# Kernel optimization log

Measured on AMD Instinct MI355X. Metric: run time of the kernel, lower is better.

The kernel has to match this reference:

```python
import jax, jax.numpy as jnp
from jax import lax
import numpy as np

D_MODEL = 2048
BATCH = 2
SEQ = 4096
DEPTH = 1

CTX_LEN = 256
GRID_W = 64
D_MIX = D_MODEL
D_LRU = D_MIX // 2
LRU_BLOCKS = 8
LRU_BS = D_LRU // LRU_BLOCKS
CONV_W = 4
LRU_C = 8.0
D_MV = D_MIX - D_LRU
M_HEADS = 8
M_DV = D_MV // M_HEADS
M_DK = M_DV // 2
D_MQK = M_HEADS * M_DK
CHUNK = 128
D_FF = ((8 * D_MODEL // 3 + 255) // 256) * 256
N_MOD = 9
EPS = 1e-6
HALF = 0.5
IN_WIDTHS = (D_LRU, D_LRU, D_MQK, D_MQK, D_MV, D_MV, 4 * M_HEADS)
D_IN = sum(IN_WIDTHS)
SPLITS = [int(s) for s in np.cumsum(IN_WIDTHS)[:-1]]


def rmsnorm(x, g):
    xf = x.astype(jnp.float32)
    y = xf * lax.rsqrt(jnp.mean(xf * xf, axis=-1, keepdims=True) + EPS)
    return (y * g.astype(jnp.float32)).astype(x.dtype)


def modulate(h, shift, scale):
    return h * (1 + scale) + shift


def swiglu(h, w_up, w_down):
    gate, up = jnp.split(h @ w_up, 2, axis=-1)
    return (jax.nn.silu(gate) * up) @ w_down


def centred_conv(x, w, b):
    T = x.shape[1]
    lo = CONV_W // 2
    xp = jnp.pad(x, ((0, 0), (lo, CONV_W - 1 - lo), (0, 0)))
    return b + sum(xp[:, k:k + T] * w[k] for k in range(CONV_W))


def linear_scan(a, bx, h0):
    bx = bx.at[:, 0].add(a[:, 0] * h0)

    def combine(l, r):
        al, bl = l
        ar, br = r
        return al * ar, ar * bl + br

    _, h = lax.associative_scan(combine, (a, bx), axis=1)
    return h


def rglru_dir(xc, w_r, b_r, w_i, b_i, lam, h0):
    B, T, _ = xc.shape
    xb = xc.reshape(B, T, LRU_BLOCKS, LRU_BS)
    r = jax.nn.sigmoid(jnp.einsum('btnc,ncd->btnd', xb, w_r).reshape(B, T, D_LRU) + b_r)
    i = jax.nn.sigmoid(jnp.einsum('btnc,ncd->btnd', xb, w_i).reshape(B, T, D_LRU) + b_i)
    log_a = -LRU_C * r * jax.nn.softplus(-lam.astype(jnp.float32))
    a = jnp.exp(log_a)
    mult = jnp.sqrt(-jnp.expm1(2.0 * log_a))
    return linear_scan(a, mult * i * xc, h0)


def rglru_bidir(u_lat, u_ctx, conv_w, conv_b, w_r, b_r, w_i, b_i, lam):
    f32 = jnp.float32
    xl = centred_conv(u_lat.astype(f32), conv_w, conv_b)
    xc = centred_conv(u_ctx.astype(f32), conv_w, conv_b)
    z = jnp.zeros((xc.shape[0], D_LRU), f32)

    def run(d, seq, h0):
        return rglru_dir(seq, w_r[d], b_r[d], w_i[d], b_i[d], lam[d], h0)

    hc_f = run(0, xc, z)
    hl_f = run(0, xl, hc_f[:, -1])
    hc_b = run(1, xc[:, ::-1], z)
    hl_b = run(1, xl[:, ::-1], hc_b[:, -1])
    return hl_f + hl_b[:, ::-1], hc_f + hc_b[:, ::-1]


def mlstm_dir(q, k, v, ig, fg, state0):
    B, H, T, DK = q.shape
    DV = v.shape[-1]
    nc = T // CHUNK

    def chunks(t):
        t = t.reshape((B, H, nc, CHUNK) + t.shape[3:])
        return jnp.moveaxis(t, 2, 0)

    log_f = jax.nn.log_sigmoid(fg)
    lower = jnp.tril(jnp.ones((CHUNK, CHUNK), dtype=bool))

    def step(state, xs):
        C, n, m = state
        qc, kc, vc, ic, lfc = xs
        bcum = jnp.cumsum(lfc, axis=-1)
        dmat = bcum[..., :, None] - bcum[..., None, :] + ic[..., None, :]
        dmat = jnp.where(lower, dmat, -jnp.inf)
        inter = bcum + m[..., None]
        m_row = jnp.maximum(inter, jnp.max(dmat, axis=-1))
        w = jnp.einsum('bhtk,bhsk->bhts', qc, kc) * jnp.exp(dmat - m_row[..., None])
        s_inter = jnp.exp(inter - m_row)
        num = s_inter[..., None] * jnp.einsum('bhvk,bhtk->bhtv', C, qc) + jnp.einsum('bhts,bhsv->bhtv', w, vc)
        den = s_inter * jnp.einsum('bhk,bhtk->bht', n, qc) + jnp.sum(w, axis=-1)
        h = num / jnp.maximum(jnp.abs(den), jnp.exp(-m_row))[..., None]
        b_last = bcum[..., -1]
        g = b_last[..., None] - bcum + ic
        m_new = jnp.maximum(b_last + m, jnp.max(g, axis=-1))
        decay = jnp.exp(b_last + m - m_new)
        wg = jnp.exp(g - m_new[..., None])
        C_new = decay[..., None, None] * C + jnp.einsum('bhs,bhsv,bhsk->bhvk', wg, vc, kc)
        n_new = decay[..., None] * n + jnp.einsum('bhs,bhsk->bhk', wg, kc)
        return (C_new, n_new, m_new), h

    state, hs = lax.scan(step, state0, (chunks(q), chunks(k), chunks(v), chunks(ig), chunks(log_f)))
    h = jnp.moveaxis(hs, 0, 2).reshape(B, H, T, DV)
    return h, state


def mlstm_prep(q, k, v, gt):
    f32 = jnp.float32
    B, T, _ = q.shape

    def heads(t, d):
        return t.astype(f32).reshape(B, T, M_HEADS, d).transpose(0, 2, 1, 3)

    gates = gt.astype(f32).reshape(B, T, 4, M_HEADS).transpose(2, 0, 3, 1)
    return heads(q, M_DK), heads(k, M_DK) * (M_DK ** -0.5), heads(v, M_DV), gates


def mlstm_bidir(lat, ctx_in):
    ql, kl, vl, gl = lat
    qc, kc, vc, gc = ctx_in
    B = qc.shape[0]
    f32 = jnp.float32
    zero = (jnp.zeros((B, M_HEADS, M_DV, M_DK), f32), jnp.zeros((B, M_HEADS, M_DK), f32),
            jnp.zeros((B, M_HEADS), f32))

    def fl(t):
        return jnp.flip(t, axis=2)

    hc_f, st_f = mlstm_dir(qc, kc, vc, gc[0], gc[1], zero)
    hl_f, _ = mlstm_dir(ql, kl, vl, gl[0], gl[1], st_f)
    hc_b, st_b = mlstm_dir(fl(qc), fl(kc), fl(vc), jnp.flip(gc[2], -1), jnp.flip(gc[3], -1), zero)
    hl_b, _ = mlstm_dir(fl(ql), fl(kl), fl(vl), jnp.flip(gl[2], -1), jnp.flip(gl[3], -1), st_b)
    return hl_f + fl(hl_b), hc_f + fl(hc_b)


def mlstm_headnorm(hh, gain):
    B, H, T, DV = hh.shape
    hh = hh * lax.rsqrt(jnp.mean(hh * hh, axis=-1, keepdims=True) + EPS)
    return hh.transpose(0, 2, 1, 3).reshape(B, T, H * DV) * gain.astype(jnp.float32)


def to_colmajor(t, rows):
    B, T, F = t.shape
    return t.reshape(B, rows, GRID_W, F).transpose(0, 2, 1, 3).reshape(B, T, F)


def from_colmajor(t, rows):
    B, T, F = t.shape
    return t.reshape(B, GRID_W, rows, F).transpose(0, 2, 1, 3).reshape(B, T, F)


def token_mix(h, hc, rows, is_last, w_in, b_mgate, lru_conv_w, lru_conv_b, lru_w_r, lru_b_r,
              lru_w_i, lru_b_i, lru_lam, mlstm_norm, w_out):
    lx, lg, q, k, v, o, gt = jnp.split(h @ w_in, SPLITS, axis=-1)
    lxc, lgc, qc, kc, vc, oc, gtc = jnp.split(hc @ w_in, SPLITS, axis=-1)
    f32 = jnp.float32
    rl, rc = rglru_bidir(lx, lxc, lru_conv_w, lru_conv_b, lru_w_r, lru_b_r, lru_w_i, lru_b_i, lru_lam)
    lru_lat = jax.nn.gelu(lg.astype(f32)) * rl
    cm = lambda t: to_colmajor(t, rows)
    ml, mc = mlstm_bidir(mlstm_prep(cm(q), cm(k), cm(v), cm(gt) + b_mgate),
                         mlstm_prep(qc, kc, vc, gtc + b_mgate))
    mls_lat = from_colmajor(mlstm_headnorm(ml, mlstm_norm), rows) * jax.nn.sigmoid(o.astype(f32))
    y = jnp.concatenate([lru_lat, mls_lat], axis=-1).astype(h.dtype) @ w_out
    if is_last:
        return y, None
    lru_c = jax.nn.gelu(lgc.astype(f32)) * rc
    mls_c = mlstm_headnorm(mc, mlstm_norm) * jax.nn.sigmoid(oc.astype(f32))
    yc = jnp.concatenate([lru_c, mls_c], axis=-1).astype(hc.dtype) @ w_out
    return y, yc


def layer(x, ctx, mod, mod_c, rows, is_last, ffn1_norm, ffn1_w_up, ffn1_w_down, mix_norm, w_in,
          b_mgate, lru_conv_w, lru_conv_b, lru_w_r, lru_b_r, lru_w_i, lru_b_i, lru_lam, mlstm_norm,
          w_out, ffn2_norm, ffn2_w_up, ffn2_w_down):
    sh1, sc1, g1, sh2, sc2, g2, sh3, sc3, g3 = jnp.split(mod, N_MOD, axis=-1)
    csh1, csc1, cg1, csh2, csc2, cg2, csh3, csc3, cg3 = jnp.split(mod_c, N_MOD, axis=-1)
    x = x + HALF * g1 * swiglu(modulate(rmsnorm(x, ffn1_norm), sh1, sc1), ffn1_w_up, ffn1_w_down)
    ctx = ctx + HALF * cg1 * swiglu(modulate(rmsnorm(ctx, ffn1_norm), csh1, csc1), ffn1_w_up, ffn1_w_down)
    h = modulate(rmsnorm(x, mix_norm), sh2, sc2)
    hc = modulate(rmsnorm(ctx, mix_norm), csh2, csc2)
    y, yc = token_mix(h, hc, rows, is_last, w_in, b_mgate, lru_conv_w, lru_conv_b, lru_w_r, lru_b_r,
                      lru_w_i, lru_b_i, lru_lam, mlstm_norm, w_out)
    x = x + g2 * y
    x = x + HALF * g3 * swiglu(modulate(rmsnorm(x, ffn2_norm), sh3, sc3), ffn2_w_up, ffn2_w_down)
    if not is_last:
        ctx = ctx + cg2 * yc
        ctx = ctx + HALF * cg3 * swiglu(modulate(rmsnorm(ctx, ffn2_norm), csh3, csc3), ffn2_w_up, ffn2_w_down)
    return x, ctx


def setup_inputs(seed: int = 0) -> dict:
    key = jax.random.key(seed)
    ks = jax.random.split(key, 32)
    f32 = jnp.float32

    def nrm(k, shape, s):
        return jax.random.normal(k, shape, f32) * s

    x = nrm(ks[0], (BATCH, SEQ, D_MODEL), 1.0)
    c = nrm(ks[1], (BATCH, D_MODEL), 1.0)
    ctx = nrm(ks[2], (BATCH, CTX_LEN, D_MODEL), 1.0)
    c_ctx = nrm(ks[3], (D_MODEL,), 1.0)
    ada_w = nrm(ks[4], (DEPTH, D_MODEL, N_MOD * D_MODEL), 0.5 * D_MODEL ** -0.5)
    ada_b = nrm(ks[5], (DEPTH, N_MOD * D_MODEL), 0.01)
    ffn1_norm = 1.0 + nrm(ks[6], (DEPTH, D_MODEL), 0.01)
    ffn1_w_up = nrm(ks[7], (DEPTH, D_MODEL, 2 * D_FF), D_MODEL ** -0.5)
    ffn1_w_down = nrm(ks[8], (DEPTH, D_FF, D_MODEL), D_FF ** -0.5)
    mix_norm = 1.0 + nrm(ks[9], (DEPTH, D_MODEL), 0.01)
    w_in = nrm(ks[10], (DEPTH, D_MODEL, D_IN), D_MODEL ** -0.5)
    f_off = jnp.stack([jnp.zeros((M_HEADS,), f32), jnp.linspace(3.0, 6.0, M_HEADS, dtype=f32)])
    b_mgate = (nrm(ks[11], (DEPTH, 2, 2, M_HEADS), 0.1) + f_off).reshape(DEPTH, 4 * M_HEADS)
    lru_conv_w = nrm(ks[12], (DEPTH, CONV_W, D_LRU), CONV_W ** -0.5)
    lru_conv_b = nrm(ks[13], (DEPTH, D_LRU), 0.01)
    lru_w_r = nrm(ks[14], (DEPTH, 2, LRU_BLOCKS, LRU_BS, LRU_BS), LRU_BS ** -0.5)
    lru_b_r = nrm(ks[15], (DEPTH, 2, D_LRU), 0.01)
    lru_w_i = nrm(ks[16], (DEPTH, 2, LRU_BLOCKS, LRU_BS, LRU_BS), LRU_BS ** -0.5)
    lru_b_i = nrm(ks[17], (DEPTH, 2, D_LRU), 0.01)
    a0 = jax.random.uniform(ks[18], (DEPTH, 2, D_LRU), f32, minval=0.9, maxval=0.999)
    lru_lam = jnp.log(a0) - jnp.log1p(-a0)
    mlstm_norm = 1.0 + nrm(ks[19], (DEPTH, D_MV), 0.01)
    w_out = nrm(ks[20], (DEPTH, D_MIX, D_MODEL), D_MIX ** -0.5)
    ffn2_norm = 1.0 + nrm(ks[21], (DEPTH, D_MODEL), 0.01)
    ffn2_w_up = nrm(ks[22], (DEPTH, D_MODEL, 2 * D_FF), D_MODEL ** -0.5)
# ... rest of the reference not shown
```

## Files before the change

kernel.hip:

```cpp
#include <hip/hip_runtime.h>
#include <hip/hip_cooperative_groups.h>
#include <cstdio>
#include <cstdint>
namespace cg = cooperative_groups;
#define STAGE 99
#define PROBE 0
namespace pg8 {
#define PG8_LAS __attribute__((address_space(3)))
typedef unsigned short bf16_t;
typedef short bf16x8 __attribute__((ext_vector_type(8)));
typedef float f32x4 __attribute__((ext_vector_type(4)));
typedef unsigned u32x4 __attribute__((ext_vector_type(4)));
constexpr int BM = 256, BK = 64, HALF = 128, HTB = HALF * BK * 2  , STAGE_BYTES = 8 * HTB, NXCD = 8, WGM = 8;

__host__ __device__ __forceinline__ int lds_byte(int r, int c) { const int st = (r >> 4) * 2 + (c >> 5), rr = r & 15, cc = c & 31, ob = rr * 64 + cc * 2; return st * 1024 + (ob ^ (((ob >> 9) & 1) << 5)); }
__host__ __device__ __forceinline__ void stage_rc(int b, int& R, int& C) { const int st = b / 1024, sb = b % 1024, swz = sb ^ (((sb >> 9) & 1) << 5); R = (st >> 1) * 16 + swz / 64; C = (st & 1) * 32 + (swz % 64) / 2; }
__host__ __device__ __forceinline__ int perm32(int rho) { const int n = rho >> 4, i = rho & 15; return 8 * (i >> 2) + 4 * n + (i & 3); }

struct Unit { int pm, pn, k0; };
struct Gemm { const bf16_t* A; const bf16_t* Bt; int M, N, K, ld; };

struct StaticOrder {
    int nM, nN, nwg, G, c;
    __host__ __device__ void init(int M, int N, int G_, int c_) { nM = M / BM; nN = N / BM; nwg = nM * nN; G = G_; c = c_; }
// ... 148 lines not shown
#define XCD_BAR_WORDS 3456
#define XB_SPIN_CAP (1u << 18)

__device__ __forceinline__ unsigned xb_ld(unsigned* p)              { return __hip_atomic_load(p, __ATOMIC_RELAXED, __HIP_MEMORY_SCOPE_AGENT); }
__device__ __forceinline__ unsigned xb_add(unsigned* p, unsigned v) { return __hip_atomic_fetch_add(p, v, __ATOMIC_RELAXED, __HIP_MEMORY_SCOPE_AGENT); }
__device__ __forceinline__ unsigned xb_xcc_id() { return (unsigned)__builtin_amdgcn_s_getreg((3 << 11) | 20) & 0xFu; }
#define XB_SPIN(cond, bar) do { unsigned _sp = 0; while (cond) { __builtin_amdgcn_s_sleep(1); \
    if ((++_sp & 255u) == 0u) { if (xb_ld(&(bar)[XB_TMO])) break; if (_sp > XB_SPIN_CAP) { atomicAdd(&(bar)[XB_TMO], 1u); break; } } } } while (0)

struct XcdBarrier {
    unsigned* bar; unsigned x;
    volatile LAS unsigned* st;
};

__device__ __forceinline__ XcdBarrier xcd_barrier_post(unsigned* bar, volatile LAS unsigned* st) {
    XcdBarrier b; b.bar = bar; b.x = xb_xcc_id(); b.st = st;
    if (threadIdx.x == 0) (void)xb_add(&bar[XB_XCNT(b.x)], 1u);
    return b;
}
__device__ __forceinline__ void xcd_barrier_complete(unsigned* bar, unsigned x, unsigned& nloc, unsigned& nx) {
    const unsigned G = gridDim.x * gridDim.y * gridDim.z;
    unsigned sum, cnt, mine, sp = 0u;
    for (;;) {
        sum = 0u; cnt = 0u; mine = 0u;
#pragma unroll
        for (unsigned j = 0; j < 16; ++j) { const unsigned c = xb_ld(&bar[XB_XCNT(j)]); sum += c; cnt += (c > 0u) ? 1u : 0u; mine = (j == x) ? c : mine; }
        if (sum == G) break;
        __builtin_amdgcn_s_sleep(1);
        if ((++sp & 255u) == 0u) { if (xb_ld(&bar[XB_TMO])) break; if (sp > XB_SPIN_CAP) { atomicAdd(&bar[XB_TMO], 1u); break; } }
    }
    nloc = mine > 0u ? mine : 1u; nx = cnt > 0u ? cnt : 1u;
}

__device__ __forceinline__ void xcd_barrier(const XcdBarrier& b) {
    asm volatile("s_waitcnt vmcnt(0)" ::: "memory");
    __syncthreads();
    if (threadIdx.x == 0) {
        unsigned* bar = b.bar;
        __builtin_amdgcn_s_waitcnt(0);
        unsigned nloc = b.st[0], nx = b.st[1];
        if (nloc == 0u) { xcd_barrier_complete(bar, b.x, nloc, nx); b.st[0] = nloc; b.st[1] = nx; }
        const unsigned old = xb_add(&bar[XB_XSUB(b.x)], 1u);
        const unsigned gen = old / nloc;
        if (old + 1u == (gen + 1u) * nloc) {
            __builtin_amdgcn_fence(__ATOMIC_RELEASE, "agent");
            asm volatile("s_waitcnt vmcnt(0)" ::: "memory");
            const unsigned og = xb_add(&bar[XB_TOP], 1u);
            const unsigned tg = og / nx;
            if (og + 1u == (tg + 1u) * nx) xb_add(&bar[XB_TOPGEN], 1u);
            else XB_SPIN(xb_ld(&bar[XB_TOPGEN]) == tg, bar);
            __builtin_amdgcn_fence(__ATOMIC_ACQUIRE, "agent");
            xb_add(&bar[XB_XGEN(b.x)], 1u);
            asm volatile("s_waitcnt vmcnt(0)" ::: "memory");
        } else {
            XB_SPIN(xb_ld(&bar[XB_XGEN(b.x)]) == gen, bar);
            __builtin_amdgcn_fence(__ATOMIC_ACQUIRE, "agent");
            asm volatile("s_waitcnt vmcnt(0)" ::: "memory");
        }
    }
    __syncthreads();
}
using pg8::bf16_t; using pg8::bf16x8; using pg8::f32x4; using pg8::u32x4;

constexpr int NTHR = 512, LDS_BYTES = 147456;
constexpr int D = 2048, SEQ = 4096, BATCH = 2, CTXL = 256, DFF = 5632, DIN = 5152, DINP = 5376;
constexpr int ML = BATCH * SEQ, MC = BATCH * CTXL, MT = ML + MC;
constexpr int NMOD = 9 * D;
constexpr float EPS = 1e-6f;
constexpr int PC_LX = 0, PC_LG = 1024, PC_Q = 2048, PC_K = 2560, PC_V = 3072, PC_O = 4096, PC_GT = 5120;
constexpr size_t MiB = 1u << 20;
constexpr size_t WS_MOD = 0, WS_WG = 1 * MiB, WS_WUP1 = 2 * MiB, WS_WDN1 = 46 * MiB, WS_WIN = 68 * MiB, WS_WOUT = 89 * MiB, WS_WUP2 = 97 * MiB, WS_WDN2 = 141 * MiB,
    WS_XN = 163 * MiB, WS_ACT = 197 * MiB  , WS_X = 291 * MiB, WS_G = 359 * MiB, WS_HL = 361 * MiB, WS_AC = 393 * MiB,
    WS_CSUM = 425 * MiB, WS_CARRY = 428 * MiB, WS_CST = 429 * MiB, WS_MSC = 464 * MiB, WS_YA = 465 * MiB, WS_CPREV = 497 * MiB, WS_END = 530 * MiB;
constexpr int CSTE = 8256;

struct Args { const float* in[25]; float* out; unsigned char* ws; int never, pad; };
constexpr size_t WS_BAR = WS_MOD + 512 * 1024;

__device__ __forceinline__ unsigned pk2(float lo, float hi) { return pg8::cvt_pk_bf16(lo, hi); }
__device__ __forceinline__ unsigned short f2bf(float f) { return (unsigned short)(pg8::cvt_pk_bf16(f, 0.f) & 0xffffu); }
__device__ __forceinline__ float bflo(unsigned w) { return __uint_as_float(w << 16); }
__device__ __forceinline__ float bfhi(unsigned w) { return __uint_as_float(w & 0xffff0000u); }
__device__ __forceinline__ float bf2f(unsigned short h) { return __uint_as_float((unsigned)h << 16); }
__device__ __forceinline__ float sigmoidf_(float x) { return 1.0f / (1.0f + __expf(-x)); }
__device__ __forceinline__ float siluf_(float x) { return x / (1.0f + __expf(-x)); }
__device__ __forceinline__ float logsigmoidf_(float x) { return fminf(x, 0.f) - log1pf(__expf(-fabsf(x))); }
__device__ __forceinline__ float gelu_tanhf_(float x) { const float u = 0.7978845608028654f * (x + 0.044715f * x * x * x); return 0.5f * x * (1.0f + tanhf(u)); }
__device__ __forceinline__ float wave_sum(float v) {
#pragma unroll
    for (int o = 1; o < 64; o <<= 1) v += __shfl_xor(v, o);
    return v;
}
__device__ __forceinline__ float wave_max(float v) {
#pragma unroll
    for (int o = 1; o < 64; o <<= 1) v = fmaxf(v, __shfl_xor(v, o));
    return v;
}
__device__ __forceinline__ float wave_incl_sum(float v, int lane) {
#pragma unroll
    for (int o = 1; o < 64; o <<= 1) { const float t = __shfl_up(v, o); if (lane >= o) v += t; }
    return v;
}
__device__ __forceinline__ float wave_incl_max(float v, int lane) {
#pragma unroll
    for (int o = 1; o < 64; o <<= 1) { const float t = __shfl_up(v, o); if (lane >= o) v = fmaxf(v, t); }
    return v;
}
__device__ __forceinline__ bf16x8 pack8(const float* p) {
    const f32x4 a = *(const f32x4*)p, b = *(const f32x4*)(p + 4);
    u32x4 w; w.x = pk2(a.x, a.y); w.y = pk2(a.z, a.w); w.z = pk2(b.x, b.y); w.w = pk2(b.z, b.w);
    return __builtin_bit_cast(bf16x8, w);
}
#define MFMA16(a, b, c) __builtin_amdgcn_mfma_f32_16x16x32_bf16((a), (b), (c), 0, 0, 0)

struct EpiSwiglu {
    static constexpr bool PERM = true, AFTER_DRAIN = false;
    bf16_t* O; int ldc;
    __device__ __forceinline__ void operator()(const f32x4 (&acc)[2][2][4][2], const pg8::Unit& u, int wr, int wc, int fr, int fq) const {
        const int row0 = u.pm * 256 + wr * 64 + fr, col0 = u.pn * 128 + wc * 32 + 8 * fq;
#pragma unroll
        for (int ai = 0; ai < 2; ++ai)
#pragma unroll
            for (int m = 0; m < 4; ++m) {
                bf16_t* rowp = O + (size_t)(row0 + ai * 128 + m * 16) * ldc + col0;
                const f32x4 g0 = acc[ai][0][m][0], g1 = acc[ai][0][m][1], u0 = acc[ai][1][m][0], u1 = acc[ai][1][m][1];
                u32x4 w;
                w.x = pk2(siluf_(g0[0]) * u0[0], siluf_(g0[1]) * u0[1]); w.y = pk2(siluf_(g0[2]) * u0[2], siluf_(g0[3]) * u0[3]);
                w.z = pk2(siluf_(g1[0]) * u1[0], siluf_(g1[1]) * u1[1]); w.w = pk2(siluf_(g1[2]) * u1[2], siluf_(g1[3]) * u1[3]);
                *(u32x4*)rowp = w;
            }
    }
};
struct EpiResid {
    static constexpr bool PERM = false, AFTER_DRAIN = false;
    const float* baseL; const float* baseC; float* out; const float* mod; int goff; float scale; float* part;
    __device__ __forceinline__ void operator()(const f32x4 (&acc)[2][2][4][2], const pg8::Unit& u, int wr, int wc, int fr, int fq) const {
        const int rowt = u.pm * 256; const int mr = rowt < ML ? (rowt >> 12) : 2;
        const float* bp = rowt < ML ? baseL : baseC - (size_t)ML * D;
        const float* gp = mod + (size_t)mr * NMOD + goff;
        const int col0 = u.pn * 256 + wc * 32 + 4 * fq;
        const bool isp = part != nullptr;
        float* op = isp ? part + (size_t)(u.k0 >> 9) * ((size_t)MC * D) - (size_t)ML * D : out;
#pragma unroll
        for (int bj = 0; bj < 2; ++bj)
#pragma unroll
            for (int n = 0; n < 2; ++n) {
                const int c = col0 + bj * 128 + n * 16;
                f32x4 gv = *(const f32x4*)(gp + c) * scale;
                if (isp) gv = (f32x4){1.f, 1.f, 1.f, 1.f};
#pragma unroll
                for (int ai = 0; ai < 2; ++ai)
#pragma unroll
                    for (int m = 0; m < 4; ++m) {
                        const size_t off = (size_t)(rowt + ai * 128 + wr * 64 + m * 16 + fr) * D + c;
                        f32x4 bs = {0.f, 0.f, 0.f, 0.f};
                        if (!isp) bs = *(const f32x4*)(bp + off);
                        *(f32x4*)(op + off) = bs + gv * acc[ai][bj][m][n];
                    }
                asm volatile("" ::: "memory");
            }
    }
};
struct EpiInProj {
    static constexpr bool PERM = true, AFTER_DRAIN = false;
    bf16_t* P; float* G; const float* bm;
    __device__ __forceinline__ void operator()(const f32x4 (&acc)[2][2][4][2], const pg8::Unit& u, int wr, int wc, int fr, int fq) const {
        const int row0 = u.pm * 256 + wr * 64 + fr, col0 = u.pn * 256 + wc * 32 + 8 * fq;
        const bool gates = (u.pn == PC_GT / 256) && (wc == 0);
#pragma unroll
        for (int ai = 0; ai < 2; ++ai)
// ... 129 lines not shown
                for (int sp = 0; sp < NSPLIT; ++sp) ps += ((const f32x4*)(part + (size_t)sp * ((size_t)MC * D) + (size_t)(m - ML) * D))[lane + 64 * j];
                v[j] += ((const f32x4*)pgate)[lane + 64 * j] * 0.5f * ps; }
        }
#pragma unroll
        for (int j = 0; j < 8; ++j) s += (v[j].x * v[j].x + v[j].y * v[j].y) + (v[j].z * v[j].z + v[j].w * v[j].w);
        const float r = 1.0f / sqrtf(wave_sum(s) * (1.0f / D) + EPS);
        unsigned long long* o8 = (unsigned long long*)(XN + (size_t)m * D) + lane;
#pragma unroll
        for (int j = 0; j < 8; ++j) {
            const f32x4 g = ((const f32x4*)gnorm)[lane + 64 * j], shv = ((const f32x4*)sh)[lane + 64 * j], scv = ((const f32x4*)scl)[lane + 64 * j];
            const f32x4 y = (v[j] * r * g) * (scv + 1.0f) + shv;
            o8[64 * j] = (unsigned long long)pk2(y.x, y.y) | ((unsigned long long)pk2(y.z, y.w) << 32);
        }
    }
}
__device__ __forceinline__ void final_norm_rows(const float* X, const float* gnorm, float* out, int gw, int NGW, int lane) {
    for (int m = gw; m < ML; m += NGW) {
        const f32x4* xr = (const f32x4*)(X + (size_t)m * D) + lane;
        f32x4 v[8]; float s = 0.f;
#pragma unroll
        for (int j = 0; j < 8; ++j) { v[j] = xr[64 * j]; s += (v[j].x * v[j].x + v[j].y * v[j].y) + (v[j].z * v[j].z + v[j].w * v[j].w); }
        const float r = 1.0f / sqrtf(wave_sum(s) * (1.0f / D) + EPS);
        f32x4* o = (f32x4*)(out + (size_t)m * D) + lane;
#pragma unroll
        for (int j = 0; j < 8; ++j) { const f32x4 g = ((const f32x4*)gnorm)[lane + 64 * j]; o[64 * j] = v[j] * r * g; }
    }
}

__device__ __forceinline__ void lru_local_item(unsigned char* lds, int item, const Args& a, int tid, int lane, int wave) {
    const bf16_t* P = (const bf16_t*)(a.ws + WS_ACT);
    const bf16_t* WG = (const bf16_t*)(a.ws + WS_WG);
    bf16_t* HL = (bf16_t*)(a.ws + WS_HL); bf16_t* AC = (bf16_t*)(a.ws + WS_AC);
    float* CSUM = (float*)(a.ws + WS_CSUM);
    float* XC = (float*)lds;
    float* LA = (float*)(lds + 33792);
    float* LB = (float*)(lds + 67584);
    float* SEG = (float*)(lds + 101376);
    const int n = item & 7, sc = item >> 3;
    int b, ck, rowbase, seqlen, chunkidx; bool islat;
    if (sc < 128) { b = sc >> 6; ck = sc & 63; rowbase = b * SEQ; seqlen = SEQ; islat = true; chunkidx = 4 + ck; }
    else { const int s2 = sc - 128; b = s2 >> 2; ck = s2 & 3; rowbase = ML + b * CTXL; seqlen = CTXL; islat = false; chunkidx = ck; }
    const int t0 = ck * 64;
    {
        const int tok = tid >> 3, c8 = tid & 7, ch0 = n * 128 + c8 * 16;
        float accv[16];
#pragma unroll
        for (int i = 0; i < 16; i += 4) { const f32x4 bb = *(const f32x4*)(a.in[13] + ch0 + i); accv[i] = bb.x; accv[i + 1] = bb.y; accv[i + 2] = bb.z; accv[i + 3] = bb.w; }
#pragma unroll
        for (int k = 0; k < 4; ++k) {
            const int t = t0 + tok + k - 2;
            if (t >= 0 && t < seqlen) {
                const u32x4* src = (const u32x4*)(P + (size_t)(rowbase + t) * DINP + PC_LX + ch0);
                const u32x4 x0 = src[0], x1 = src[1];
                const float* cw = a.in[12] + k * 1024 + ch0;
                const unsigned xw[8] = {x0.x, x0.y, x0.z, x0.w, x1.x, x1.y, x1.z, x1.w};
#pragma unroll
                for (int i = 0; i < 8; ++i) { accv[2 * i] += cw[2 * i] * bflo(xw[i]); accv[2 * i + 1] += cw[2 * i + 1] * bfhi(xw[i]); }
            }
        }
#pragma unroll
        for (int i = 0; i < 16; i += 4) *(f32x4*)(XC + tok * 132 + c8 * 16 + i) = (f32x4){accv[i], accv[i + 1], accv[i + 2], accv[i + 3]};
    }
    __syncthreads();
    const int fr = lane & 15, fq = lane >> 4;
#pragma unroll 1
    for (int d = 0; d < 2; ++d) {
        {
            const int col = 16 * wave + fr, ch = n * 128 + col;
            const bf16_t* wg = WG + (size_t)((n * 2 + d) * 2) * 16384 + (size_t)col * 128 + fq * 8;
            bf16x8 Br[4], Bi[4];
#pragma unroll
            for (int ks = 0; ks < 4; ++ks) { Br[ks] = *(const bf16x8*)(wg + ks * 32); Bi[ks] = *(const bf16x8*)(wg + 16384 + ks * 32); }
            const float brv = a.in[15][d * 1024 + ch], biv = a.in[17][d * 1024 + ch];
            const float sp = log1pf(__expf(-a.in[18][d * 1024 + ch]));
#pragma unroll
            for (int m = 0; m < 4; ++m) {
                f32x4 ar = {0.f, 0.f, 0.f, 0.f}, ai = {0.f, 0.f, 0.f, 0.f};
#pragma unroll
                for (int ks = 0; ks < 4; ++ks) { const bf16x8 A = pack8(XC + (16 * m + fr) * 132 + ks * 32 + fq * 8); ar = MFMA16(A, Br[ks], ar); ai = MFMA16(A, Bi[ks], ai); }
#pragma unroll
                for (int j = 0; j < 4; ++j) {
                    const int tok = 16 * m + 4 * fq + j;
                    const float r = sigmoidf_(ar[j] + brv), ii = sigmoidf_(ai[j] + biv);
                    const float la = -8.0f * r * sp, av = __expf(la), mult = sqrtf(fmaxf(-expm1f(2.0f * la), 0.f));
                    LA[tok * 132 + col] = av; LB[tok * 132 + col] = mult * ii * XC[tok * 132 + col];
                }
            }
        }
        __syncthreads();
        {
            const int seg = tid >> 7, ch = tid & 127;
            float hl[16], Al[16]; float h = 0.f, A = 1.f;
#pragma unroll
            for (int qi = 0; qi < 16; ++qi) { const int q = seg * 16 + qi, tok = d ? 63 - q : q; const float av = LA[tok * 132 + ch], bx = LB[tok * 132 + ch]; h = av * h + bx; A *= av; hl[qi] = h; Al[qi] = A; }
            SEG[(seg * 128 + ch) * 2] = A; SEG[(seg * 128 + ch) * 2 + 1] = h;
            __syncthreads();
            float carry = 0.f, Ap = 1.f;
#pragma unroll
            for (int s = 0; s < 3; ++s) if (s < seg) { const float As = SEG[(s * 128 + ch) * 2], hs = SEG[(s * 128 + ch) * 2 + 1]; carry = As * carry + hs; Ap *= As; }
            float Hlast = 0.f, Alast = 0.f;
#pragma unroll
            for (int qi = 0; qi < 16; ++qi) {
                const int q = seg * 16 + qi, tok = d ? 63 - q : q;
                const float H = hl[qi] + Al[qi] * carry, Ac = Al[qi] * Ap; Hlast = H; Alast = Ac;
                if (islat) { const size_t o = ((size_t)d * ML + rowbase + t0 + tok) * 1024 + n * 128 + ch; HL[o] = f2bf(H); AC[o] = f2bf(Ac); }
            }
            if (seg == 3) { const size_t o = ((size_t)((d * 2 + b) * 68 + chunkidx) * 2) * 1024 + n * 128 + ch; CSUM[o] = Alast; CSUM[o + 1024] = Hlast; }
        }
        __syncthreads();
    }
}

__device__ __forceinline__ void lru_carry(const Args& a, int gtid, int nthr) {
    const float* __restrict__ CSUM = (const float*)(a.ws + WS_CSUM);
    float* __restrict__ CARRY = (float*)(a.ws + WS_CARRY);
    for (int idx = gtid; idx < 4096; idx += nthr) {
        const int ch = idx & 1023, b = (idx >> 10) & 1, d = idx >> 11;
        const float* base = CSUM + (size_t)((d * 2 + b) * 68) * 2 * 1024 + ch;
        float carry = 0.f;
#pragma unroll 1
        for (int half = 0; half < 2; ++half) {
            float Av[34], hv[34];
#pragma unroll
            for (int s = 0; s < 34; ++s) { const int st = half * 34 + s; const int chunk = d == 0 ? st : (st < 4 ? 3 - st : 71 - st);
                Av[s] = base[(size_t)(chunk * 2) * 1024]; hv[s] = base[(size_t)(chunk * 2 + 1) * 1024]; }
#pragma unroll
            for (int s = 0; s < 34; ++s) { const int st = half * 34 + s; const int chunk = d == 0 ? st : (st < 4 ? 3 - st : 71 - st);
                if (chunk >= 4) CARRY[(size_t)((d * 2 + b) * 64 + (chunk - 4)) * 1024 + ch] = carry;
                carry = Av[s] * carry + hv[s]; }
        }
    }
}

__device__ __forceinline__ void lru_combine_rows(const Args& a, int gw, int NGW, int lane) {
    const bf16_t* P = (const bf16_t*)(a.ws + WS_ACT);
    const bf16_t* HL = (const bf16_t*)(a.ws + WS_HL); const bf16_t* AC = (const bf16_t*)(a.ws + WS_AC);
    const float* CARRY = (const float*)(a.ws + WS_CARRY);
    bf16_t* YA = (bf16_t*)(a.ws + WS_YA);
    for (int r = gw; r < ML; r += NGW) {
        const int b = r >> 12, ck = (r & 4095) >> 6;
#pragma unroll
        for (int jj = 0; jj < 2; ++jj) {
            const int ch = 8 * lane + 512 * jj;
            const u32x4 hf = *(const u32x4*)(HL + (size_t)r * 1024 + ch), af = *(const u32x4*)(AC + (size_t)r * 1024 + ch);
            const u32x4 hb = *(const u32x4*)(HL + ((size_t)ML + r) * 1024 + ch), ab = *(const u32x4*)(AC + ((size_t)ML + r) * 1024 + ch);
            const u32x4 lg = *(const u32x4*)(P + (size_t)r * DINP + PC_LG + ch);
            const float* cfp = CARRY + (size_t)((0 * 2 + b) * 64 + ck) * 1024 + ch; const float* cbp = CARRY + (size_t)((1 * 2 + b) * 64 + ck) * 1024 + ch;
            const f32x4 cf0 = *(const f32x4*)cfp, cf1 = *(const f32x4*)(cfp + 4), cb0 = *(const f32x4*)cbp, cb1 = *(const f32x4*)(cbp + 4);
            const float cf[8] = {cf0.x, cf0.y, cf0.z, cf0.w, cf1.x, cf1.y, cf1.z, cf1.w}, cb[8] = {cb0.x, cb0.y, cb0.z, cb0.w, cb1.x, cb1.y, cb1.z, cb1.w};
            const unsigned hfw[4] = {hf.x, hf.y, hf.z, hf.w}, afw[4] = {af.x, af.y, af.z, af.w}, hbw[4] = {hb.x, hb.y, hb.z, hb.w}, abw[4] = {ab.x, ab.y, ab.z, ab.w}, lgw[4] = {lg.x, lg.y, lg.z, lg.w};
            unsigned ow[4];
#pragma unroll
            for (int i = 0; i < 4; ++i) {
                const float r0 = bflo(hfw[i]) + bflo(afw[i]) * cf[2 * i] + bflo(hbw[i]) + bflo(abw[i]) * cb[2 * i];
                const float r1 = bfhi(hfw[i]) + bfhi(afw[i]) * cf[2 * i + 1] + bfhi(hbw[i]) + bfhi(abw[i]) * cb[2 * i + 1];
                ow[i] = pk2(gelu_tanhf_(bflo(lgw[i])) * r0, gelu_tanhf_(bfhi(lgw[i])) * r1);
            }
            *(u32x4*)(YA + (size_t)r * D + ch) = (u32x4){ow[0], ow[1], ow[2], ow[3]};
        }
    }
}

__device__ __forceinline__ int mrow_lat(int b, int p) { return b * SEQ + ((p & 63) << 6) + (p >> 6); }

__device__ __forceinline__ void mlstm_local_item(unsigned char* lds, int item, const Args& a, int tid, int lane, int wave) {
    const bf16_t* P = (const bf16_t*)(a.ws + WS_ACT);
    const float* Gt = (const float*)(a.ws + WS_G);
    float* CST = (float*)(a.ws + WS_CST); float* MSC = (float*)(a.ws + WS_MSC);
    bf16_t* VT = (bf16_t*)lds;
    bf16_t* KW = (bf16_t*)(lds + 34816);
    float* WGs = (float*)(lds + 69632);
    const int cidx = item % 34, bh = item / 34, h = bh & 7, b = bh >> 3;
    const int chain0 = (b * 8 + h) * 2;
#define MROW(j) (cidx < 2 ? ML + b * CTXL + cidx * 128 + (j) : mrow_lat(b, (cidx - 2) * 128 + (j)))
    if (wave < 2) {
        const int d = wave;
        const int j0 = d ? 127 - 2 * lane : 2 * lane, j1 = d ? 126 - 2 * lane : 2 * lane + 1;
        const float* g0p = Gt + (size_t)MROW(j0) * 32 + h; const float* g1p = Gt + (size_t)MROW(j1) * 32 + h;
        const float ig0 = g0p[(2 * d) * 8], fg0 = g0p[(2 * d + 1) * 8], ig1 = g1p[(2 * d) * 8], fg1 = g1p[(2 * d + 1) * 8];
        const float l0 = logsigmoidf_(fg0), l1 = logsigmoidf_(fg1);
        const float s1 = l0 + l1, incl = wave_incl_sum(s1, lane), excl = incl - s1, bc0 = excl + l0, bc1 = excl + s1;
        const float blast = __shfl(incl, 63);
        const float gg0 = blast - bc0 + ig0, gg1 = blast - bc1 + ig1;
        const float mloc = wave_max(fmaxf(gg0, gg1));
        WGs[d * 128 + j0] = __expf(gg0 - mloc); WGs[d * 128 + j1] = __expf(gg1 - mloc);
        if (lane == 0) { MSC[(size_t)((chain0 + d) * 34 + cidx) * 2] = mloc; MSC[(size_t)((chain0 + d) * 34 + cidx) * 2 + 1] = blast; }
    }
    const int j = tid >> 2, q4 = tid & 3; const size_t prow = (size_t)MROW(j) * DINP;
    {
        const u32x4* vs = (const u32x4*)(P + prow + PC_V + h * 128 + q4 * 32);
#pragma unroll
        for (int c = 0; c < 4; ++c) { const u32x4 x = vs[c]; const unsigned xw[4] = {x.x, x.y, x.z, x.w};
#pragma unroll
            for (int i = 0; i < 4; ++i) { VT[(q4 * 32 + c * 8 + 2 * i) * 136 + j] = (bf16_t)(xw[i] & 0xffffu); VT[(q4 * 32 + c * 8 + 2 * i + 1) * 136 + j] = (bf16_t)(xw[i] >> 16); } }
    }
    const u32x4* ks_ = (const u32x4*)(P + prow + PC_K + h * 64 + q4 * 16);
    const u32x4 k0 = ks_[0], k1 = ks_[1];
    __syncthreads();
    {
        const unsigned kw[8] = {k0.x, k0.y, k0.z, k0.w, k1.x, k1.y, k1.z, k1.w};
#pragma unroll
        for (int d = 0; d < 2; ++d) { const float w = WGs[d * 128 + j] * 0.125f;
#pragma unroll
            for (int i = 0; i < 8; ++i) { KW[(d * 64 + q4 * 16 + 2 * i) * 136 + j] = f2bf(bflo(kw[i]) * w); KW[(d * 64 + q4 * 16 + 2 * i + 1) * 136 + j] = f2bf(bfhi(kw[i]) * w); } }
    }
    __syncthreads();
    const int fr = lane & 15, fq = lane >> 4;
#pragma unroll
    for (int d = 0; d < 2; ++d) {
        f32x4 acc[4];
#pragma unroll
        for (int nt = 0; nt < 4; ++nt) acc[nt] = (f32x4){0.f, 0.f, 0.f, 0.f};
#pragma unroll
        for (int ks = 0; ks < 4; ++ks) {
            const bf16x8 A = *(const bf16x8*)(VT + (16 * wave + fr) * 136 + ks * 32 + fq * 8);
#pragma unroll
            for (int nt = 0; nt < 4; ++nt) { const bf16x8 B = *(const bf16x8*)(KW + (d * 64 + 16 * nt + fr) * 136 + ks * 32 + fq * 8); acc[nt] = MFMA16(A, B, acc[nt]); }
        }
        float* dst = CST + (size_t)((chain0 + d) * 34 + cidx) * CSTE;
#pragma unroll
        for (int nt = 0; nt < 4; ++nt)
#pragma unroll
            for (int i = 0; i < 4; ++i) dst[(16 * wave + 4 * fq + i) * 64 + 16 * nt + fr] = acc[nt][i];
    }
    if (tid < 128) { const int d = tid >> 6, k = tid & 63; float s = 0.f;
        for (int jj = 0; jj < 128; jj += 2) { const unsigned w = *(const unsigned*)(KW + (d * 64 + k) * 136 + jj); s += bflo(w) + bfhi(w); }
        CST[(size_t)((chain0 + d) * 34 + cidx) * CSTE + 8192 + k] = s; }
    __syncthreads();
#undef MROW
}

__device__ __forceinline__ void mlstm_state_scan(const Args& a, int gtid, int nthr) {
    const float* __restrict__ CST = (const float*)(a.ws + WS_CST);
    const float* __restrict__ MSC = (const float*)(a.ws + WS_MSC);
    float* __restrict__ CPREV = (float*)(a.ws + WS_CPREV);
    float* __restrict__ MPREV = (float*)(a.ws + WS_MSC + 65536);
    for (int idx = gtid; idx < 32 * CSTE; idx += nthr) {
        const int chain = idx / CSTE, e = idx - chain * CSTE, d = chain & 1;
        float tv[34];
#pragma unroll
        for (int s = 0; s < 34; ++s) { const int cidx = d == 0 ? s : (s < 2 ? 1 - s : 35 - s); tv[s] = CST[(size_t)(chain * 34 + cidx) * CSTE + e]; }
        float val = 0.f, m = 0.f;
#pragma unroll
        for (int s = 0; s < 34; ++s) {
            const int cidx = d == 0 ? s : (s < 2 ? 1 - s : 35 - s);
            const float mloc = MSC[(size_t)(chain * 34 + cidx) * 2], bl = MSC[(size_t)(chain * 34 + cidx) * 2 + 1];
            if (cidx >= 2) { CPREV[(size_t)(chain * 32 + cidx - 2) * CSTE + e] = val; if (e == 0) MPREV[chain * 32 + cidx - 2] = m; }
            const float mn = fmaxf(bl + m, mloc);
            val = __expf(bl + m - mn) * val + __expf(mloc - mn) * tv[s]; m = mn;
        }
    }
}

__device__ __forceinline__ void mlstm_out_item(unsigned char* lds, int item, const Args& a, int tid, int lane, int wave) {
    const bf16_t* P = (const bf16_t*)(a.ws + WS_ACT);
    const float* Gt = (const float*)(a.ws + WS_G);
    const float* CPREV = (const float*)(a.ws + WS_CPREV); const float* MPREV = (const float*)(a.ws + WS_MSC + 65536);
    bf16_t* YA = (bf16_t*)(a.ws + WS_YA);
    bf16_t* Qs = (bf16_t*)lds;
    bf16_t* Ks = (bf16_t*)(lds + 18432);
    bf16_t* VT = (bf16_t*)(lds + 36864);
    bf16_t* Ws = (bf16_t*)(lds + 71680);
    bf16_t* Cs = (bf16_t*)(lds + 106496);
    float* BC = (float*)(lds + 127232);
    float* UU = (float*)(lds + 127232 + 1024);
    float* MM = (float*)(lds + 127232 + 2048);
    float* MP = (float*)(lds + 127232 + 3072);
    const int c = item & 31, bh = item >> 5, h = bh & 7, b = bh >> 3;
    const int chain0 = (b * 8 + h) * 2;
    if (wave < 2) {
        const int d = wave; const float mprev = MPREV[(chain0 + d) * 32 + c];
        const int j0 = d ? 127 - 2 * lane : 2 * lane, j1 = d ? 126 - 2 * lane : 2 * lane + 1;
        const float* g0p = Gt + (size_t)mrow_lat(b, c * 128 + j0) * 32 + h; const float* g1p = Gt + (size_t)mrow_lat(b, c * 128 + j1) * 32 + h;
        const float ig0 = g0p[(2 * d) * 8], fg0 = g0p[(2 * d + 1) * 8], ig1 = g1p[(2 * d) * 8], fg1 = g1p[(2 * d + 1) * 8];
        const float l0 = logsigmoidf_(fg0), l1 = logsigmoidf_(fg1);
        const float s1 = l0 + l1, incl = wave_incl_sum(s1, lane), excl = incl - s1, bc0 = excl + l0, bc1 = excl + s1;
        const float u0 = ig0 - bc0, u1 = ig1 - bc1;
        const float p1 = fmaxf(u0, u1), inclm = wave_incl_max(p1, lane);
        float exclm = __shfl_up(inclm, 1); if (lane == 0) exclm = -INFINITY;
        BC[d * 128 + j0] = bc0; BC[d * 128 + j1] = bc1; UU[d * 128 + j0] = u0; UU[d * 128 + j1] = u1;
        MM[d * 128 + j0] = fmaxf(mprev, fmaxf(exclm, u0)); MM[d * 128 + j1] = fmaxf(mprev, fmaxf(exclm, p1));
        if (lane == 0) MP[d] = mprev;
    }
    {
        const int j = tid >> 2, q4 = tid & 3; const size_t prow = (size_t)mrow_lat(b, c * 128 + j) * DINP;
        const u32x4* qs_ = (const u32x4*)(P + prow + PC_Q + h * 64 + q4 * 16);
        *(u32x4*)(Qs + j * 72 + q4 * 16) = qs_[0]; *(u32x4*)(Qs + j * 72 + q4 * 16 + 8) = qs_[1];
        const u32x4* ks_ = (const u32x4*)(P + prow + PC_K + h * 64 + q4 * 16);
#pragma unroll
        for (int cc = 0; cc < 2; ++cc) { const u32x4 x = ks_[cc]; u32x4 y;
            y.x = pk2(bflo(x.x) * 0.125f, bfhi(x.x) * 0.125f); y.y = pk2(bflo(x.y) * 0.125f, bfhi(x.y) * 0.125f); y.z = pk2(bflo(x.z) * 0.125f, bfhi(x.z) * 0.125f); y.w = pk2(bflo(x.w) * 0.125f, bfhi(x.w) * 0.125f);
            *(u32x4*)(Ks + j * 72 + q4 * 16 + cc * 8) = y; }
        const u32x4* vs = (const u32x4*)(P + prow + PC_V + h * 128 + q4 * 32);
#pragma unroll
        for (int cc = 0; cc < 4; ++cc) { const u32x4 x = vs[cc]; const unsigned xw[4] = {x.x, x.y, x.z, x.w};
#pragma unroll
            for (int i = 0; i < 4; ++i) { VT[(q4 * 32 + cc * 8 + 2 * i) * 136 + j] = (bf16_t)(xw[i] & 0xffffu); VT[(q4 * 32 + cc * 8 + 2 * i + 1) * 136 + j] = (bf16_t)(xw[i] >> 16); } }
    }
    for (int i = tid; i < 540; i += NTHR) ((unsigned*)(Cs + 129 * 72))[i] = 0u;
    __syncthreads();
    const int fr = lane & 15, fq = lane >> 4, trow = 16 * wave + 4 * fq;
    f32x4 S[8];
#pragma unroll
    for (int nt = 0; nt < 8; ++nt) S[nt] = (f32x4){0.f, 0.f, 0.f, 0.f};
#pragma unroll
    for (int ks = 0; ks < 2; ++ks) {
        const bf16x8 A = *(const bf16x8*)(Qs + (16 * wave + fr) * 72 + ks * 32 + fq * 8);
#pragma unroll
        for (int nt = 0; nt < 8; ++nt) { const bf16x8 B = *(const bf16x8*)(Ks + (16 * nt + fr) * 72 + ks * 32 + fq * 8); S[nt] = MFMA16(A, B, S[nt]); }
    }
    f32x4 hsum[8];
#pragma unroll
    for (int nt = 0; nt < 8; ++nt) hsum[nt] = (f32x4){0.f, 0.f, 0.f, 0.f};
#pragma unroll 1
    for (int d = 0; d < 2; ++d) {
        { const f32x4* src = (const f32x4*)(CPREV + (size_t)((chain0 + d) * 32 + c) * CSTE);
          for (int i = tid; i < CSTE / 4; i += NTHR) { const f32x4 x = src[i]; const int e = i * 4, v = e >> 6, k = e & 63;
              *(unsigned long long*)(Cs + v * 72 + k) = (unsigned long long)pk2(x.x, x.y) | ((unsigned long long)pk2(x.z, x.w) << 32); } }
        float Mt[4], den2[4];
#pragma unroll
        for (int i = 0; i < 4; ++i) { Mt[i] = MM[d * 128 + trow + i]; den2[i] = 0.f; }
#pragma unroll
        for (int nt = 0; nt < 8; ++nt) {
            const int s = 16 * nt + fr; const float us = UU[d * 128 + s];
#pragma unroll
            for (int i = 0; i < 4; ++i) { const int t = trow + i; const bool ok = d ? (s >= t) : (s <= t);
                const float wv = ok ? S[nt][i] * __expf(us - Mt[i]) : 0.f; den2[i] += wv; Ws[t * 136 + s] = f2bf(wv); }
        }
#pragma unroll
        for (int i = 0; i < 4; ++i) { float v = den2[i]; v += __shfl_xor(v, 1); v += __shfl_xor(v, 2); v += __shfl_xor(v, 4); v += __shfl_xor(v, 8); den2[i] = v; }
        __syncthreads();
        f32x4 O[9];
#pragma unroll
        for (int nt = 0; nt < 9; ++nt) O[nt] = (f32x4){0.f, 0.f, 0.f, 0.f};
#pragma unroll
        for (int ks = 0; ks < 2; ++ks) {
            const bf16x8 A = *(const bf16x8*)(Qs + (16 * wave + fr) * 72 + ks * 32 + fq * 8);
#pragma unroll
            for (int nt = 0; nt < 9; ++nt) { const bf16x8 B = *(const bf16x8*)(Cs + (16 * nt + fr) * 72 + ks * 32 + fq * 8); O[nt] = MFMA16(A, B, O[nt]); }
        }
        const float mprev = MP[d];
        float si[4], den1[4];
#pragma unroll
        for (int i = 0; i < 4; ++i) { si[i] = __expf(mprev - Mt[i]); den1[i] = __shfl(O[8][i], lane & 48); }
#pragma unroll
        for (int nt = 0; nt < 8; ++nt)
#pragma unroll
            for (int i = 0; i < 4; ++i) O[nt][i] *= si[i];
#pragma unroll
        for (int ks = 0; ks < 4; ++ks) {
            const bf16x8 A = *(const bf16x8*)(Ws + (16 * wave + fr) * 136 + ks * 32 + fq * 8);
#pragma unroll
            for (int nt = 0; nt < 8; ++nt) { const bf16x8 B = *(const bf16x8*)(VT + (16 * nt + fr) * 136 + ks * 32 + fq * 8); O[nt] = MFMA16(A, B, O[nt]); }
        }
#pragma unroll
        for (int i = 0; i < 4; ++i) {
            const float den = si[i] * den1[i] + den2[i];
            const float dn = fmaxf(fabsf(den), __expf(-(BC[d * 128 + trow + i] + Mt[i])));
            const float inv = 1.0f / dn;
#pragma unroll
            for (int nt = 0; nt < 8; ++nt) hsum[nt][i] += O[nt][i] * inv;
        }
        __syncthreads();
    }
    const float* gain = a.in[19] + h * 128;
#pragma unroll
    for (int i = 0; i < 4; ++i) {
        float ss = 0.f;
#pragma unroll
        for (int nt = 0; nt < 8; ++nt) ss += hsum[nt][i] * hsum[nt][i];
        ss += __shfl_xor(ss, 1); ss += __shfl_xor(ss, 2); ss += __shfl_xor(ss, 4); ss += __shfl_xor(ss, 8);
        const float rinv = 1.0f / sqrtf(ss * (1.0f / 128.0f) + EPS);
        const size_t row = (size_t)mrow_lat(b, c * 128 + trow + i);
#pragma unroll
        for (int nt = 0; nt < 8; ++nt) { const int v = 16 * nt + fr;
            const float o = bf2f(P[row * DINP + PC_O + h * 128 + v]);
            YA[row * D + 1024 + h * 128 + v] = f2bf(hsum[nt][i] * rinv * gain[v] * sigmoidf_(o)); }
    }
    __syncthreads();
}

#ifndef PROBE
#define PROBE 0
#endif
#ifndef STAGE
#define STAGE 99
#endif
__global__ void __launch_bounds__(NTHR, 2) mega(Args a) {
    extern __shared__ __attribute__((aligned(16))) unsigned char lds[];
    cg::grid_group grid = cg::this_grid();
    const int tid = threadIdx.x, lane = tid & 63, wave = __builtin_amdgcn_readfirstlane(tid >> 6);
    const int G = gridDim.x, gw = blockIdx.x * 8 + wave, NGW = G * 8;
    unsigned char* ws = a.ws;
    float* mod = (float*)(ws + WS_MOD);
    bf16_t* XN = (bf16_t*)(ws + WS_XN);
    bf16_t* ACT = (bf16_t*)(ws + WS_ACT);
    bf16_t* P = (bf16_t*)(ws + WS_ACT);
    float* X = (float*)(ws + WS_X);
    PG8_LAS unsigned char* ldsl = (PG8_LAS unsigned char*)lds;
    volatile LAS unsigned* MISC = (volatile LAS unsigned*)(ldsl + (LDS_BYTES - 64));
    if (tid < 16) MISC[tid] = 0u;
    __syncthreads();
    const XcdBarrier xbar = xcd_barrier_post((unsigned*)(ws + WS_BAR), MISC + 8);
    if (a.never) grid.sync();
#define GSYNC() xcd_barrier(xbar)

    phase0(a, lds, tid, lane, wave);
    GSYNC();
#if PROBE == 6
    for (int i = 0; i < 10; ++i) GSYNC();
#endif
#if PROBE == 1
    phase0(a, lds, tid, lane, wave);
    GSYNC();
#endif
    norm_mod_rows(a.in[0], a.in[2], MT, a.in[6], mod, 0, XN, gw, NGW, lane);
    GSYNC();
    { pg8::Gemm g{XN, (const bf16_t*)(ws + WS_WUP1), MT, 2 * DFF, D, D}; pg8::StaticOrder S; S.init(MT, 2 * DFF, G, (int)blockIdx.x);
      EpiSwiglu E{ACT, DFF}; pg8::gemm_phase<EpiSwiglu, pg8::StaticOrder, true, true>(ldsl, g, S, E); }
    GSYNC();
#if PROBE == 2
    { pg8::Gemm g{XN, (const bf16_t*)(ws + WS_WUP1), MT, 2 * DFF, D, D}; pg8::StaticOrder S; S.init(MT, 2 * DFF, G, (int)blockIdx.x);
      EpiSwiglu E{ACT, DFF}; pg8::gemm_phase<EpiSwiglu, pg8::StaticOrder, true, true>(ldsl, g, S, E); }
    GSYNC();
#endif
    { pg8::Gemm g{ACT, (const bf16_t*)(ws + WS_WDN1), ML, D, DFF, DFF}; pg8::StaticOrder S; S.init(ML, D, G, (int)blockIdx.x);
      EpiResid E{a.in[0], a.in[2], X, mod, 2 * D, 0.5f, nullptr}; pg8::gemm_phase<EpiResid, pg8::StaticOrder, true, true>(ldsl, g, S, E); }
    { pg8::Gemm g{ACT, (const bf16_t*)(ws + WS_WDN1), MT, D, KSPLIT, DFF}; SplitOrder S; S.init(G, (int)blockIdx.x);
      EpiResid E{a.in[0], a.in[2], X, mod, 2 * D, 0.5f, (float*)(ws + WS_HL)}; pg8::gemm_phase<EpiResid, SplitOrder, true, true>(ldsl, g, S, E); }
    GSYNC();
#if STAGE >= 2
    norm_mod_rows(X, a.in[2], MT, a.in[9], mod, 1, XN, gw, NGW, lane, (const float*)(ws + WS_HL), mod + (size_t)2 * NMOD + 2 * D);
    GSYNC();
    { pg8::Gemm g{XN, (const bf16_t*)(ws + WS_WIN), MT, DINP, D, D}; pg8::StaticOrder S; S.init(MT, DINP, G, (int)blockIdx.x);
      EpiInProj E{P, (float*)(ws + WS_G), a.in[11]}; pg8::gemm_phase<EpiInProj, pg8::StaticOrder, true, true>(ldsl, g, S, E); }
    GSYNC();
    for (int it = blockIdx.x; it < 1088 + 544; it += G) {
        if (it < 1088) lru_local_item(lds, it, a, tid, lane, wave);
        else mlstm_local_item(lds, it - 1088, a, tid, lane, wave);
    }
    GSYNC();
    lru_carry(a, blockIdx.x * NTHR + tid, G * NTHR);
    mlstm_state_scan(a, blockIdx.x * NTHR + tid, G * NTHR);
    GSYNC();
    for (int it = blockIdx.x; it < 512; it += G) mlstm_out_item(lds, it, a, tid, lane, wave);
    lru_combine_rows(a, gw, NGW, lane);
    GSYNC();
#if PROBE == 3
    for (int it = blockIdx.x; it < 1088 + 544; it += G) {
        if (it < 1088) lru_local_item(lds, it, a, tid, lane, wave);
        else mlstm_local_item(lds, it - 1088, a, tid, lane, wave);
    }
    GSYNC();
#endif
#if PROBE == 4
    lru_carry(a, blockIdx.x * NTHR + tid, G * NTHR);
    mlstm_state_scan(a, blockIdx.x * NTHR + tid, G * NTHR);
    GSYNC();
#endif
#if PROBE == 5
    for (int it = blockIdx.x; it < 512; it += G) mlstm_out_item(lds, it, a, tid, lane, wave);
    lru_combine_rows(a, gw, NGW, lane);
    GSYNC();
#endif
    { pg8::Gemm g{(const bf16_t*)(ws + WS_YA), (const bf16_t*)(ws + WS_WOUT), ML, D, D, D}; pg8::StaticOrder S; S.init(ML, D, G, (int)blockIdx.x);
      EpiResid E{X, X, X, mod, 5 * D, 1.0f, nullptr}; pg8::gemm_phase<EpiResid, pg8::StaticOrder, true, true>(ldsl, g, S, E); }
    GSYNC();
#endif
#if STAGE >= 3
    norm_mod_rows(X, X, ML, a.in[21], mod, 2, XN, gw, NGW, lane);
    GSYNC();
    { pg8::Gemm g{XN, (const bf16_t*)(ws + WS_WUP2), ML, 2 * DFF, D, D}; pg8::StaticOrder S; S.init(ML, 2 * DFF, G, (int)blockIdx.x);
      EpiSwiglu E{ACT, DFF}; pg8::gemm_phase<EpiSwiglu, pg8::StaticOrder, true, true>(ldsl, g, S, E); }
    GSYNC();
    { pg8::Gemm g{ACT, (const bf16_t*)(ws + WS_WDN2), ML, D, DFF, DFF}; pg8::StaticOrder S; S.init(ML, D, G, (int)blockIdx.x);
      EpiResid E{X, X, X, mod, 8 * D, 0.5f, nullptr}; pg8::gemm_phase<EpiResid, pg8::StaticOrder, true, true>(ldsl, g, S, E); }
    GSYNC();
#endif
    final_norm_rows(X, a.in[24], a.out, gw, NGW, lane);
}

extern "C" void kernel_launch(void* const* d_in, const int* in_sizes, int n_in, void* d_out, int out_size, void* d_ws, size_t ws_size, hipStream_t stream) {
    static int grid = 0;
    if (grid == 0) {
        if (n_in != 25 || out_size != ML * D || ws_size < WS_END) { fprintf(stderr, "kernel_launch: unexpected shapes (n_in %d out %d ws %zu)\n", n_in, out_size, ws_size); grid = -1; return; }
        int dev = 0, cus = 0, per_cu = 0;
        hipGetDevice(&dev);
        hipDeviceGetAttribute(&cus, hipDeviceAttributeMultiprocessorCount, dev);
        hipFuncSetAttribute((const void*)mega, hipFuncAttributeMaxDynamicSharedMemorySize, LDS_BYTES);
        hipOccupancyMaxActiveBlocksPerMultiprocessor(&per_cu, (const void*)mega, NTHR, LDS_BYTES);
        if (per_cu < 1) fprintf(stderr, "kernel_launch: occupancy query says %d blocks per CU\n", per_cu);
        (void)hipGetLastError();
        grid = cus;
    }
    if (grid < 0) return;
    if (hipMemsetAsync((char*)d_ws + WS_BAR, 0, 16384, stream) != hipSuccess) { fprintf(stderr, "kernel_launch: memset of the barrier words failed\n"); return; }
    Args a{};
    for (int i = 0; i < 25; ++i) a.in[i] = (const float*)d_in[i];
    a.out = (float*)d_out; a.ws = (unsigned char*)d_ws;
    void* args[] = {&a};
    hipError_t e = hipLaunchCooperativeKernel((const void*)mega, dim3(grid), dim3(NTHR), args, LDS_BYTES, stream);
    if (e != hipSuccess) fprintf(stderr, "cooperative launch failed: %s (grid %d)\n", hipGetErrorString(e), grid);
}
```

Measured before the change: 1.753 ms.

## Use fast math intrinsics, vectorize mLSTM state scan, remap load thread indexing

Sigmoid, SiLU and GELU now use the hardware reciprocal, and GELU is rewritten in sigmoid form. The expm1 in the RG-LRU gate is replaced by a polynomial/exp hybrid, and the sqrt by the raw builtin. The mLSTM cross-chunk state scan processes four elements per thread with vector loads and stores, in two halves to limit register pressure. The Q/K/V staging loads remap threads so consecutive threads cover consecutive tokens, and new PROBE blocks (disabled by default) are added. The changes trade some accuracy from the approximate intrinsics for fewer instructions and better memory throughput in the scan and local items.

```diff
diff --git a/kernel.hip b/kernel.hip
--- a/kernel.hip
+++ b/kernel.hip
@@ -254,10 +254,13 @@
 __device__ __forceinline__ float bflo(unsigned w) { return __uint_as_float(w << 16); }
 __device__ __forceinline__ float bfhi(unsigned w) { return __uint_as_float(w & 0xffff0000u); }
 __device__ __forceinline__ float bf2f(unsigned short h) { return __uint_as_float((unsigned)h << 16); }
-__device__ __forceinline__ float sigmoidf_(float x) { return 1.0f / (1.0f + __expf(-x)); }
-__device__ __forceinline__ float siluf_(float x) { return x / (1.0f + __expf(-x)); }
+__device__ __forceinline__ float sigmoidf_(float x) { return __builtin_amdgcn_rcpf(1.0f + __expf(-x)); }
+__device__ __forceinline__ float siluf_(float x) { return x * __builtin_amdgcn_rcpf(1.0f + __expf(-x)); }
 __device__ __forceinline__ float logsigmoidf_(float x) { return fminf(x, 0.f) - log1pf(__expf(-fabsf(x))); }
-__device__ __forceinline__ float gelu_tanhf_(float x) { const float u = 0.7978845608028654f * (x + 0.044715f * x * x * x); return 0.5f * x * (1.0f + tanhf(u)); }
+__device__ __forceinline__ float gelu_tanhf_(float x) { const float u2 = 1.5957691216057308f * (x + 0.044715f * x * x * x); return x * __builtin_amdgcn_rcpf(1.0f + __expf(-u2)); }
+__device__ __forceinline__ float neg_expm1f_(float x) {
+    const float p = -x * (1.0f + x * 0.5f * (1.0f + x * (1.0f / 3.0f) * (1.0f + x * 0.25f * (1.0f + x * 0.2f * (1.0f + x * (1.0f / 6.0f))))));
+    return x > -0.3f ? p : 1.0f - __expf(x); }
 __device__ __forceinline__ float wave_sum(float v) {
 #pragma unroll
     for (int o = 1; o < 64; o <<= 1) v += __shfl_xor(v, o);
@@ -553,7 +556,7 @@
                 for (int j = 0; j < 4; ++j) {
                     const int tok = 16 * m + 4 * fq + j;
                     const float r = sigmoidf_(ar[j] + brv), ii = sigmoidf_(ai[j] + biv);
-                    const float la = -8.0f * r * sp, av = __expf(la), mult = sqrtf(fmaxf(-expm1f(2.0f * la), 0.f));
+                    const float la = -8.0f * r * sp, av = __expf(la), mult = __builtin_amdgcn_sqrtf(neg_expm1f_(2.0f * la));
                     LA[tok * 132 + col] = av; LB[tok * 132 + col] = mult * ii * XC[tok * 132 + col];
                 }
             }
@@ -657,7 +660,7 @@
         WGs[d * 128 + j0] = __expf(gg0 - mloc); WGs[d * 128 + j1] = __expf(gg1 - mloc);
         if (lane == 0) { MSC[(size_t)((chain0 + d) * 34 + cidx) * 2] = mloc; MSC[(size_t)((chain0 + d) * 34 + cidx) * 2 + 1] = blast; }
     }
-    const int j = tid >> 2, q4 = tid & 3; const size_t prow = (size_t)MROW(j) * DINP;
+    const int j = tid & 127, q4 = tid >> 7; const size_t prow = (size_t)MROW(j) * DINP;
     {
         const u32x4* vs = (const u32x4*)(P + prow + PC_V + h * 128 + q4 * 32);
 #pragma unroll
@@ -706,19 +709,22 @@
     const float* __restrict__ MSC = (const float*)(a.ws + WS_MSC);
     float* __restrict__ CPREV = (float*)(a.ws + WS_CPREV);
     float* __restrict__ MPREV = (float*)(a.ws + WS_MSC + 65536);
-    for (int idx = gtid; idx < 32 * CSTE; idx += nthr) {
-        const int chain = idx / CSTE, e = idx - chain * CSTE, d = chain & 1;
-        float tv[34];
-#pragma unroll
-        for (int s = 0; s < 34; ++s) { const int cidx = d == 0 ? s : (s < 2 ? 1 - s : 35 - s); tv[s] = CST[(size_t)(chain * 34 + cidx) * CSTE + e]; }
-        float val = 0.f, m = 0.f;
-#pragma unroll
-        for (int s = 0; s < 34; ++s) {
-            const int cidx = d == 0 ? s : (s < 2 ? 1 - s : 35 - s);
-            const float mloc = MSC[(size_t)(chain * 34 + cidx) * 2], bl = MSC[(size_t)(chain * 34 + cidx) * 2 + 1];
-            if (cidx >= 2) { CPREV[(size_t)(chain * 32 + cidx - 2) * CSTE + e] = val; if (e == 0) MPREV[chain * 32 + cidx - 2] = m; }
-            const float mn = fmaxf(bl + m, mloc);
-            val = __expf(bl + m - mn) * val + __expf(mloc - mn) * tv[s]; m = mn;
+    for (int idx = gtid; idx < 32 * (CSTE / 4); idx += nthr) {
+        const int chain = idx / (CSTE / 4), e = (idx - chain * (CSTE / 4)) * 4, d = chain & 1;
+        f32x4 val = {0.f, 0.f, 0.f, 0.f}; float m = 0.f;
+#pragma unroll 1
+        for (int half = 0; half < 2; ++half) {
+            f32x4 tv[17];
+#pragma unroll
+            for (int s = 0; s < 17; ++s) { const int st = half * 17 + s; const int cidx = d == 0 ? st : (st < 2 ? 1 - st : 35 - st); tv[s] = *(const f32x4*)(CST + (size_t)(chain * 34 + cidx) * CSTE + e); }
+#pragma unroll
+            for (int s = 0; s < 17; ++s) {
+                const int st = half * 17 + s; const int cidx = d == 0 ? st : (st < 2 ? 1 - st : 35 - st);
+                const float mloc = MSC[(size_t)(chain * 34 + cidx) * 2], bl = MSC[(size_t)(chain * 34 + cidx) * 2 + 1];
+                if (cidx >= 2) { *(f32x4*)(CPREV + (size_t)(chain * 32 + cidx - 2) * CSTE + e) = val; if (e == 0) MPREV[chain * 32 + cidx - 2] = m; }
+                const float mn = fmaxf(bl + m, mloc);
+                val = val * __expf(bl + m - mn) + tv[s] * __expf(mloc - mn); m = mn;
+            }
         }
     }
 }
@@ -754,7 +760,7 @@
         if (lane == 0) MP[d] = mprev;
     }
     {
-        const int j = tid >> 2, q4 = tid & 3; const size_t prow = (size_t)mrow_lat(b, c * 128 + j) * DINP;
+        const int j = tid & 127, q4 = tid >> 7; const size_t prow = (size_t)mrow_lat(b, c * 128 + j) * DINP;
         const u32x4* qs_ = (const u32x4*)(P + prow + PC_Q + h * 64 + q4 * 16);
         *(u32x4*)(Qs + j * 72 + q4 * 16) = qs_[0]; *(u32x4*)(Qs + j * 72 + q4 * 16 + 8) = qs_[1];
         const u32x4* ks_ = (const u32x4*)(P + prow + PC_K + h * 64 + q4 * 16);
@@ -917,6 +923,22 @@
     for (int it = blockIdx.x; it < 512; it += G) mlstm_out_item(lds, it, a, tid, lane, wave);
     lru_combine_rows(a, gw, NGW, lane);
     GSYNC();
+#if PROBE == 7
+    for (int it = blockIdx.x; it < 1088; it += G) lru_local_item(lds, it, a, tid, lane, wave);
+    GSYNC();
+#endif
+#if PROBE == 8
+    for (int it = blockIdx.x; it < 544; it += G) mlstm_local_item(lds, it, a, tid, lane, wave);
+    GSYNC();
+#endif
+#if PROBE == 9
+    for (int it = blockIdx.x; it < 512; it += G) mlstm_out_item(lds, it, a, tid, lane, wave);
+    GSYNC();
+#endif
+#if PROBE == 12
+    mlstm_state_scan(a, blockIdx.x * NTHR + tid, G * NTHR);
+    GSYNC();
+#endif
 #if PROBE == 3
     for (int it = blockIdx.x; it < 1088 + 544; it += G) {
         if (it < 1088) lru_local_item(lds, it, a, tid, lane, wave);
```

New measurement: 1.681 ms. -4.1%, faster.
